# Kernel tuning notes

Measured on AMD Instinct MI355X. Metric: run time of the kernel, lower is better.

The kernel has to match this reference:

```python
"""Hybrid decoder layer with parallel head groups (Hymba-style integration).

Inputs:
  x   : (BATCH, SEQ, D_MODEL) residual stream
  mem : (BATCH, N_MEM, D_MODEL) fixed memory tokens
Output:
  (BATCH, SEQ, D_MODEL) = final RMSNorm of the residual stream after DEPTH layers.

Each layer: RMSNorm -> one combined input projection whose columns are split among
  * stick-breaking attention heads (q, k, v; strictly causal, no softmax, no positions)
  * short gated convolution channels (B, C, h; y = B * conv3(C * h), causal depthwise)
  * memory cross-attention query heads (k, v come from the RMSNorm-ed memory)
  * a SiLU gate path spanning the whole mixing width
Branch outputs are RMS-normalised per group, concatenated, multiplied by SiLU(gate) and
sent through one output projection, then added to the residual stream.
"""
import jax, jax.numpy as jnp
from jax import lax

D_MODEL = 1024
BATCH = 1
SEQ = 16384
DEPTH = 1

HEAD_DIM = 64
SB_HEADS = 8
SB_WIDTH = SB_HEADS * HEAD_DIM
CONV_GROUPS = 4
CONV_WIDTH_CH = CONV_GROUPS * HEAD_DIM
MEM_HEADS = 4
MEM_WIDTH = MEM_HEADS * HEAD_DIM
MIX_WIDTH = SB_WIDTH + CONV_WIDTH_CH + MEM_WIDTH
N_MEM = 256
CONV_K = 3
SB_BLOCK = 128
EPS = 1e-6

SPLIT_POINTS = [
    SB_WIDTH,
    2 * SB_WIDTH,
    3 * SB_WIDTH,
    3 * SB_WIDTH + CONV_WIDTH_CH,
    3 * SB_WIDTH + 2 * CONV_WIDTH_CH,
    3 * SB_WIDTH + 3 * CONV_WIDTH_CH,
    3 * SB_WIDTH + 3 * CONV_WIDTH_CH + MEM_WIDTH,
]
PROJ_WIDTH = 3 * SB_WIDTH + 3 * CONV_WIDTH_CH + MEM_WIDTH + MIX_WIDTH


def _rmsnorm(x, g):
    xf = x.astype(jnp.float32)
    y = xf * lax.rsqrt(jnp.mean(xf * xf, axis=-1, keepdims=True) + EPS)
    return (y * g.astype(jnp.float32)).astype(x.dtype)


def _stick_breaking_attention(q, k, v):
    """q, k, v: (B, T, H, Dh). A[t,s] = sigmoid(z_ts) * prod_{s<j<t} (1 - sigmoid(z_tj)), s < t."""
    b, t, h, dh = q.shape
    nblk = t // SB_BLOCK
    scale = dh ** -0.5
    key_pos = jnp.arange(t)
    q_blocks = q.reshape(b, nblk, SB_BLOCK, h, dh).transpose(1, 0, 2, 3, 4)
    starts = jnp.arange(nblk) * SB_BLOCK

    def block(args):
        q_blk, start = args
        q_pos = start + jnp.arange(SB_BLOCK)
        z = jnp.einsum('bqhd,bkhd->bhqk', q_blk, k,
                       preferred_element_type=jnp.float32) * scale
        before = key_pos[None, :] < q_pos[:, None]
        log_not = jnp.where(before, jax.nn.log_sigmoid(-z), 0.0)
        suffix = lax.cumsum(log_not, axis=3, reverse=True) - log_not
        w = jnp.where(before, jnp.exp(jax.nn.log_sigmoid(z) + suffix), 0.0)
        return jnp.einsum('bhqk,bkhd->bqhd', w.astype(v.dtype), v)

    out = lax.map(block, (q_blocks, starts))
    return out.transpose(1, 0, 2, 3, 4).reshape(b, t, h, dh)


def _causal_depthwise_conv(u, w, bias):
    """u: (B,T,C); w: (CONV_K, C); out[t] = sum_i w[i] * u[t - (CONV_K-1) + i] + bias."""
    c = u.shape[-1]
    y = lax.conv_general_dilated(
        u, w[:, None, :].astype(u.dtype), window_strides=(1,),
        padding=[(CONV_K - 1, 0)], dimension_numbers=('NWC', 'WIO', 'NWC'),
        feature_group_count=c)
    return y + bias.astype(u.dtype)


def _memory_attention(q, mk, mv):
    """q: (B,T,H,Dh); mk, mv: (B,M,H,Dh). Softmax cross-attention over memory tokens."""
    s = jnp.einsum('bthd,bmhd->bhtm', q, mk,
                   preferred_element_type=jnp.float32) * (q.shape[-1] ** -0.5)
    p = jax.nn.softmax(s, axis=-1)
    return jnp.einsum('bhtm,bmhd->bthd', p.astype(mv.dtype), mv)


def setup_inputs(seed: int = 0) -> dict:
    key = jax.random.key(seed)
    ks = jax.random.split(key, 14)
    f32 = jnp.float32
    x = jax.random.normal(ks[0], (BATCH, SEQ, D_MODEL), f32)
    mem = jax.random.normal(ks[1], (BATCH, N_MEM, D_MODEL), f32)
    g_in = 1.0 + 0.02 * jax.random.normal(ks[2], (DEPTH, D_MODEL), f32)
    w_in = jax.random.normal(ks[3], (DEPTH, D_MODEL, PROJ_WIDTH), f32) * D_MODEL ** -0.5
    conv_w = jax.random.normal(ks[4], (DEPTH, CONV_K, CONV_WIDTH_CH), f32) * CONV_K ** -0.5
    conv_b = 0.01 * jax.random.normal(ks[5], (DEPTH, CONV_WIDTH_CH), f32)
    g_mem = 1.0 + 0.02 * jax.random.normal(ks[6], (DEPTH, D_MODEL), f32)
    w_mem_kv = jax.random.normal(ks[7], (DEPTH, D_MODEL, 2 * MEM_WIDTH), f32) * D_MODEL ** -0.5
    g_sb_out = 1.0 + 0.02 * jax.random.normal(ks[8], (DEPTH, SB_WIDTH), f32)
    g_conv_out = 1.0 + 0.02 * jax.random.normal(ks[9], (DEPTH, CONV_WIDTH_CH), f32)
    g_mem_out = 1.0 + 0.02 * jax.random.normal(ks[10], (DEPTH, MEM_WIDTH), f32)
    w_out = jax.random.normal(ks[11], (DEPTH, MIX_WIDTH, D_MODEL), f32) * MIX_WIDTH ** -0.5
    g_final = 1.0 + 0.02 * jax.random.normal(ks[12], (D_MODEL,), f32)
    return {"x": x, "mem": mem, "g_in": g_in, "w_in": w_in, "conv_w": conv_w,
            "conv_b": conv_b, "g_mem": g_mem, "w_mem_kv": w_mem_kv,
            "g_sb_out": g_sb_out, "g_conv_out": g_conv_out, "g_mem_out": g_mem_out,
            "w_out": w_out, "g_final": g_final}


def reference(x, mem, g_in, w_in, conv_w, conv_b, g_mem, w_mem_kv,
              g_sb_out, g_conv_out, g_mem_out, w_out, g_final):
    b, t, _ = x.shape
    for l in range(DEPTH):
        h = _rmsnorm(x, g_in[l])
        proj = h @ w_in[l]
        q_sb, k_sb, v_sb, u_c, b_c, c_c, q_mem, gate = jnp.split(proj, SPLIT_POINTS, axis=-1)

        y_sb = _stick_breaking_attention(
            q_sb.reshape(b, t, SB_HEADS, HEAD_DIM),
            k_sb.reshape(b, t, SB_HEADS, HEAD_DIM),
            v_sb.reshape(b, t, SB_HEADS, HEAD_DIM)).reshape(b, t, SB_WIDTH)

        y_conv = b_c * _causal_depthwise_conv(c_c * u_c, conv_w[l], conv_b[l])

        m = _rmsnorm(mem, g_mem[l])
        mk, mv = jnp.split(m @ w_mem_kv[l], 2, axis=-1)
        nm = mem.shape[1]
        y_mem = _memory_attention(
            q_mem.reshape(b, t, MEM_HEADS, HEAD_DIM),
            mk.reshape(b, nm, MEM_HEADS, HEAD_DIM),
            mv.reshape(b, nm, MEM_HEADS, HEAD_DIM)).reshape(b, t, MEM_WIDTH)

        y = jnp.concatenate([_rmsnorm(y_sb, g_sb_out[l]),
                             _rmsnorm(y_conv, g_conv_out[l]),
                             _rmsnorm(y_mem, g_mem_out[l])], axis=-1)
        x = x + (y * jax.nn.silu(gate)) @ w_out[l]
    return _rmsnorm(x, g_final)
```

## Files before the change

### kernel.hip

```cpp
#include <hip/hip_runtime.h>
#include <hip/hip_cooperative_groups.h>
#include <cstdio>
namespace cg = cooperative_groups;

#ifndef COOP
#define COOP 1
#endif
#ifndef PROBE_DUP
#define PROBE_DUP -1
#endif

#define LAS __attribute__((address_space(3)))
typedef unsigned short bf16_t;
typedef short bf16x8 __attribute__((ext_vector_type(8)));
typedef short s16x4 __attribute__((ext_vector_type(4)));
typedef float f32x4 __attribute__((ext_vector_type(4)));
typedef float f32x2 __attribute__((ext_vector_type(2)));
typedef float f32x16 __attribute__((ext_vector_type(16)));
typedef unsigned u32x4 __attribute__((ext_vector_type(4)));
typedef unsigned u32x2 __attribute__((ext_vector_type(2)));
typedef __bf16 bf2_t __attribute__((ext_vector_type(2)));
#define DI __device__ __forceinline__

constexpr int T = 16384, D = 1024, PROJ = 3584, NMEM = 256;
constexpr float EPS = 1e-6f;
constexpr float QSCALE = 0.125f * 1.4426950408889634f;
constexpr float SB_STOP_F = 0x1p-48f;
constexpr int XCD_BAR_WORDS_C = 3456;
constexpr int LDS_MAIN = 4096 + 64 * 2048;

constexpr size_t OPS_ROWS = 16384 + 256 + 3584 + 512;
constexpr size_t WS_OPS = 0;
constexpr size_t WS_WOUT = WS_OPS + OPS_ROWS * 2048;
constexpr size_t WS_QK = WS_WOUT + (size_t)1024 * 2048;
constexpr size_t WS_VT = WS_QK + (size_t)T * 2048;
constexpr size_t WS_R = WS_VT + (size_t)512 * T * 2;
constexpr size_t WS_MK = WS_R + (size_t)T * 4096;
constexpr size_t WS_MVT = WS_MK + (size_t)256 * 512;
constexpr size_t WS_Y = WS_OPS;
constexpr size_t WS_SSQ = WS_MVT + (size_t)256 * 512;
constexpr size_t WS_BAR = WS_SSQ + (size_t)4 * T * 4;
constexpr size_t WS_PCNT = WS_BAR + (size_t)XCD_BAR_WORDS_C * 4;
constexpr size_t WS_END = WS_PCNT + (size_t)64 * 256;

struct Params {
    const float *x, *mem, *g_in, *w_in, *conv_w, *conv_b, *g_mem, *w_kv, *g_sb, *g_conv, *g_memo, *w_out, *g_final;
    float* out;
    unsigned char* ws;
};

DI unsigned pk_bf16(float lo, float hi) { f32x2 v = {lo, hi}; bf2_t b = __builtin_convertvector(v, bf2_t); return __builtin_bit_cast(unsigned, b); }
DI float bf_lo(unsigned u) { return __uint_as_float(u << 16); }
DI float bf_hi(unsigned u) { return __uint_as_float(u & 0xffff0000u); }
DI float wave_sum(float v) { v += __shfl_xor(v, 32); v += __shfl_xor(v, 16); v += __shfl_xor(v, 8); v += __shfl_xor(v, 4); v += __shfl_xor(v, 2); v += __shfl_xor(v, 1); return v; }
DI float silu(float x) { return x * __builtin_amdgcn_rcpf(1.0f + __builtin_amdgcn_exp2f(-1.4426950408889634f * x)); }
#define MFMA32(a, b, c) __builtin_amdgcn_mfma_f32_32x32x16_bf16((a), (b), (c), 0, 0, 0)

#define XB_TMO      128
#define XB_XCNT(j)  (256  + 64 * (j))
#define XB_XSUB(j)  (1280 + 64 * (j))
#define XB_XGEN(j)  (2304 + 64 * (j))
#define XB_TOP      3328
#define XB_TOPGEN   3392
#define XCD_BAR_WORDS 3456
#define XB_SPIN_CAP (1u << 18)
DI unsigned xb_ld(unsigned* p)              { return __hip_atomic_load(p, __ATOMIC_RELAXED, __HIP_MEMORY_SCOPE_AGENT); }
DI unsigned xb_add(unsigned* p, unsigned v) { return __hip_atomic_fetch_add(p, v, __ATOMIC_RELAXED, __HIP_MEMORY_SCOPE_AGENT); }
DI unsigned xb_xcc_id() { return (unsigned)__builtin_amdgcn_s_getreg((3 << 11) | 20) & 0xFu; }
#define XB_SPIN(cond, bar) do { unsigned _sp = 0; while (cond) { __builtin_amdgcn_s_sleep(1); \
    if ((++_sp & 255u) == 0u) { if (xb_ld(&(bar)[XB_TMO])) break; if (_sp > XB_SPIN_CAP) { atomicAdd(&(bar)[XB_TMO], 1u); break; } } } } while (0)
struct XcdBarrier { unsigned* bar; unsigned x; volatile LAS unsigned* st; };
DI XcdBarrier xcd_barrier_post(unsigned* bar, volatile LAS unsigned* st) {
    XcdBarrier b; b.bar = bar; b.x = xb_xcc_id(); b.st = st;
    if (threadIdx.x == 0) (void)xb_add(&bar[XB_XCNT(b.x)], 1u);
    return b;
}
DI void xcd_barrier_complete(unsigned* bar, unsigned x, unsigned& nloc, unsigned& nx) {
    const unsigned G = gridDim.x * gridDim.y * gridDim.z;
    unsigned sum, cnt, mine, sp = 0u;
    for (;;) {
        sum = 0u; cnt = 0u; mine = 0u;
#pragma unroll
        for (unsigned j = 0; j < 16; ++j) { const unsigned c = xb_ld(&bar[XB_XCNT(j)]); sum += c; cnt += (c > 0u) ? 1u : 0u; mine = (j == x) ? c : mine; }
        if (sum == G) break;
        __builtin_amdgcn_s_sleep(1);
        if ((++sp & 255u) == 0u) { if (xb_ld(&bar[XB_TMO])) break; if (sp > XB_SPIN_CAP) { atomicAdd(&bar[XB_TMO], 1u); break; } }
    }
    nloc = mine > 0u ? mine : 1u; nx = cnt > 0u ? cnt : 1u;
}
struct NoHook { DI void operator()() const {} };
template <class Hook = NoHook> DI void xcd_barrier(const XcdBarrier& b, const Hook& hook = Hook()) {
    asm volatile("s_waitcnt vmcnt(0)" ::: "memory");
    __syncthreads();
    if (threadIdx.x >= 64) hook();
    if (threadIdx.x == 0) {
        unsigned* bar = b.bar;
        __builtin_amdgcn_s_waitcnt(0);
        unsigned nloc = b.st[0], nx = b.st[1];
        if (nloc == 0u) { xcd_barrier_complete(bar, b.x, nloc, nx); b.st[0] = nloc; b.st[1] = nx; }
        const unsigned old = xb_add(&bar[XB_XSUB(b.x)], 1u);
        const unsigned gen = old / nloc;
        if (old + 1u == (gen + 1u) * nloc) {
            __builtin_amdgcn_fence(__ATOMIC_RELEASE, "agent");
            asm volatile("s_waitcnt vmcnt(0)" ::: "memory");
            const unsigned og = xb_add(&bar[XB_TOP], 1u);
            const unsigned tg = og / nx;
            if (og + 1u == (tg + 1u) * nx) xb_add(&bar[XB_TOPGEN], 1u);
            else XB_SPIN(xb_ld(&bar[XB_TOPGEN]) == tg, bar);
            __builtin_amdgcn_fence(__ATOMIC_ACQUIRE, "agent");
            xb_add(&bar[XB_XGEN(b.x)], 1u);
            asm volatile("s_waitcnt vmcnt(0)" ::: "memory");
        } else {
            XB_SPIN(xb_ld(&bar[XB_XGEN(b.x)]) == gen, bar);
            __builtin_amdgcn_fence(__ATOMIC_ACQUIRE, "agent");
            asm volatile("s_waitcnt vmcnt(0)" ::: "memory");
        }
    }
    __syncthreads();
    if (threadIdx.x < 64) hook();
}

DI void prep_row(const f32x4 (&v)[4], const f32x4 (&gg)[4], bf16_t* dst, int lane) {
    float ss = 0.f;
#pragma unroll
    for (int j = 0; j < 4; ++j) ss += (v[j][0] * v[j][0] + v[j][1] * v[j][1]) + (v[j][2] * v[j][2] + v[j][3] * v[j][3]);
    ss = wave_sum(ss);
    const float rs = rsqrtf(ss * (1.0f / 1024.0f) + EPS);
#pragma unroll
    for (int j = 0; j < 4; ++j) {
        u32x2 w; w.x = pk_bf16(v[j][0] * rs * gg[j][0], v[j][1] * rs * gg[j][1]); w.y = pk_bf16(v[j][2] * rs * gg[j][2], v[j][3] * rs * gg[j][3]);
        *(u32x2*)(dst + 256 * j + 4 * lane) = w; }
}
DI void prep_phase(const Params& p, unsigned char* lds) {
    int tid = threadIdx.x; asm volatile("" : "+v"(tid));
    const int wid = tid >> 6, lane = tid & 63;
    bf16_t* ops = (bf16_t*)(p.ws + WS_OPS);
    float* tile = (float*)lds;
    for (int si = blockIdx.x; si < 256; si += gridDim.x) {
        const int kt = si >> 4, ns = si & 15;
        const int row = tid >> 3, c = (tid & 7) * 8;
        f32x4 la[5], lb[5];
#pragma unroll
        for (int j = 0; j < 5; ++j) { const int ti = ns * 5 + j; const float* src; int N, nt;
            if (ti < 56) { src = p.w_in; N = PROJ; nt = ti; } else if (ti < 72) { src = p.w_out; N = 1024; nt = ti - 56; } else { src = p.w_kv; N = 512; nt = ti - 72; }
            const float* sp = src + (size_t)(kt * 64 + row) * N + nt * 64 + c; la[j] = *(const f32x4*)sp; lb[j] = *(const f32x4*)(sp + 4); }
#pragma unroll
        for (int j = 0; j < 5; ++j) { float* tp = tile + j * (64 * 65) + row * 65 + c;
#pragma unroll
            for (int i = 0; i < 4; ++i) { tp[i] = la[j][i]; tp[4 + i] = lb[j][i]; } }
        __syncthreads();
        const int n = tid >> 3, kc = (tid & 7) * 8;
#pragma unroll
        for (int j = 0; j < 5; ++j) { const int ti = ns * 5 + j; bf16_t* dst; int nt;
            if (ti < 56) { dst = ops + (size_t)16640 * 1024; nt = ti; } else if (ti < 72) { dst = (bf16_t*)(p.ws + WS_WOUT); nt = ti - 56; } else { dst = ops + (size_t)20224 * 1024; nt = ti - 72; }
            const float* tp = tile + j * (64 * 65) + n; float v[8];
#pragma unroll
            for (int i = 0; i < 8; ++i) v[i] = tp[(kc + i) * 65];
            u32x4 w; w.x = pk_bf16(v[0], v[1]); w.y = pk_bf16(v[2], v[3]); w.z = pk_bf16(v[4], v[5]); w.w = pk_bf16(v[6], v[7]);
            *(u32x4*)(dst + (size_t)(nt * 64 + n) * 1024 + kt * 64 + kc) = w; }
        __syncthreads();
    }
    const int nw = gridDim.x * 8, gw = blockIdx.x * 8 + wid;
    {
        f32x4 gg[4];
#pragma unroll
        for (int j = 0; j < 4; ++j) gg[j] = *(const f32x4*)(p.g_in + 256 * j + 4 * lane);
        for (int row = gw; row < T; row += 2 * nw) {
            const int rowB = row + nw; const bool hasB = rowB < T; const int rb = hasB ? rowB : row;
            const float* srcA = p.x + (size_t)row * D; const float* srcB = p.x + (size_t)rb * D;
            f32x4 va[4], vb[4];
#pragma unroll
            for (int j = 0; j < 4; ++j) va[j] = *(const f32x4*)(srcA + 256 * j + 4 * lane);
#pragma unroll
            for (int j = 0; j < 4; ++j) vb[j] = *(const f32x4*)(srcB + 256 * j + 4 * lane);
            __builtin_amdgcn_sched_barrier(0);
            prep_row(va, gg, ops + (size_t)row * 1024, lane);
            if (hasB) prep_row(vb, gg, ops + (size_t)rb * 1024, lane);
        }
    }
    if (gw < NMEM) {
        f32x4 gg[4], va[4];
#pragma unroll
// ... 21 lines not shown
        const int xcd = L & 7, off = L >> 3, wgid = xcd * 112 + off;
        const int vpm = xcd * 8 + ((wgid % 112) & 7), vpn = (wgid % 112) >> 3;
        if (vpn < 4) { u.pm = vpm; u.pn = 65 + vpn; u.kind = 0; u.om = vpm; u.on = vpn; }
        else if (vpn < 6) { u.pm = 65 + vpn; u.pn = vpm; u.kind = 1; u.om = vpn - 4; u.on = vpm; }
        else { u.pm = vpm; u.pn = 65 + vpn; u.kind = 2; u.om = vpm; u.on = vpn - 6; }
        return true;
    }
};
struct OutOrder {
    int G, c;
    DI bool next(int i, Unit& u) const {
        const int L = i * G + c;
        if (L >= 256) return false;
        const int xcd = L & 7, off = L >> 3;
        u.pm = xcd * 8 + (off & 7); u.pn = off >> 3; u.kind = 0; u.om = u.pm; u.on = u.pn; return true;
    }
};

struct EpiProj {
    static constexpr bool PERM = true, AFTER_DRAIN = false;
    bf16_t *qk, *vt, *r, *mk, *mvt;
    DI void operator()(const f32x4 (&acc)[2][2][4][2], const Unit& u, int wr, int wc, int fr, int fq) const {
        bf16_t* base; int ldc; float sc = 1.0f;
        if (u.kind == 0) { base = qk; ldc = 1024; if (u.on < 2) sc = QSCALE; }
        else if (u.kind == 1) { base = vt; ldc = T; }
        else if (u.kind == 2) { base = r; ldc = 2048; if (u.on == 3) sc = QSCALE; }
        else if (u.kind == 3) { base = mk; ldc = 256; }
        else { base = mvt; ldc = 256; }
        const int row0 = u.om * BM + wr * 64 + fr, col0 = u.on * BM + wc * 32 + 8 * fq;
#pragma unroll
        for (int ai = 0; ai < 2; ++ai)
#pragma unroll
            for (int m = 0; m < 4; ++m) { bf16_t* rowp = base + (size_t)(row0 + ai * HALF + m * 16) * ldc + col0;
#pragma unroll
                for (int bj = 0; bj < 2; ++bj) { const f32x4 v0 = acc[ai][bj][m][0] * sc, v1 = acc[ai][bj][m][1] * sc;
                    u32x4 w; w.x = pk_bf16(v0[0], v0[1]); w.y = pk_bf16(v0[2], v0[3]); w.z = pk_bf16(v1[0], v1[1]); w.w = pk_bf16(v1[2], v1[3]);
                    *(u32x4*)(rowp + bj * HALF) = w; } }
    }
};

template <bool FUSE_SYNC> struct EpiFinal {
    static constexpr bool PERM = false, AFTER_DRAIN = true;
    const float* x; const float* gf; float* out; float* ssq; XcdBarrier xb; unsigned* pcnt;
    DI void load_x(f32x4 (&acc)[2][2][4][2], const Unit& u, int tid) const {
        const int wid = tid >> 6, lane = tid & 63, wr = wid >> 2, wc = wid & 3, fr = lane & 15, fq = lane >> 4;
        const int row0 = u.pm * BM + wr * 64 + fr, col0 = u.pn * BM + wc * 32 + 4 * fq;
#pragma unroll
        for (int ai = 0; ai < 2; ++ai)
#pragma unroll
            for (int m = 0; m < 4; ++m) { const float* xr = x + (size_t)(row0 + ai * HALF + m * 16) * D + col0;
#pragma unroll
                for (int bj = 0; bj < 2; ++bj)
#pragma unroll
                    for (int n = 0; n < 2; ++n) acc[ai][bj][m][n] = *(const f32x4*)(xr + bj * HALF + n * 16); }
    }
    DI void fused(f32x4 (&acc)[2][2][4][2], const Unit& u, int wr, int wc, int fr, int fq, LAS unsigned char* lds, int wid, int lane) const {
        LAS float* P = (LAS float*)lds;
        const int row0 = u.pm * BM + wr * 64 + fr, col0 = u.pn * BM + wc * 32 + 4 * fq;
#pragma unroll
        for (int ai = 0; ai < 2; ++ai)
#pragma unroll
            for (int m = 0; m < 4; ++m) { float s = 0.f;
#pragma unroll
                for (int bj = 0; bj < 2; ++bj)
#pragma unroll
                    for (int n = 0; n < 2; ++n) { const f32x4 a = acc[ai][bj][m][n]; s += (a[0] * a[0] + a[1] * a[1]) + (a[2] * a[2] + a[3] * a[3]); }
                s += __shfl_xor(s, 16); s += __shfl_xor(s, 32);
                if (fq == 0) P[(ai * HALF + wr * 64 + m * 16 + fr) * 4 + wc] = s; }
        __syncthreads();
        if constexpr (!FUSE_SYNC) { if (wid * 64 + lane < 256) { const int rr = wid * 64 + lane; const float s = (P[rr * 4 + 0] + P[rr * 4 + 1]) + (P[rr * 4 + 2] + P[rr * 4 + 3]); ssq[(size_t)u.pn * T + u.pm * BM + rr] = s; } }
        if constexpr (FUSE_SYNC) {
            unsigned* slots = (unsigned*)ssq; unsigned* cnt = pcnt + 64 * u.pm;
            if (wid < 4) { const int rr = wid * 64 + lane; const float s = (P[rr * 4 + 0] + P[rr * 4 + 1]) + (P[rr * 4 + 2] + P[rr * 4 + 3]);
                __hip_atomic_store(slots + (size_t)u.pn * T + u.pm * BM + rr, __float_as_uint(s), __ATOMIC_RELAXED, __HIP_MEMORY_SCOPE_AGENT);
                asm volatile("s_waitcnt vmcnt(0)" ::: "memory");
                if (lane == 0) __hip_atomic_fetch_add(cnt, 1u, __ATOMIC_RELAXED, __HIP_MEMORY_SCOPE_AGENT); }
            if (wid == 0) {
                unsigned polls = 0;
                while ((unsigned)__builtin_amdgcn_readfirstlane(__hip_atomic_load(cnt, __ATOMIC_RELAXED, __HIP_MEMORY_SCOPE_AGENT)) < 16u) { if (++polls > (1u << 20)) break; __builtin_amdgcn_s_sleep(1); }
                __builtin_amdgcn_fence(__ATOMIC_ACQUIRE, "agent");
            }
            asm volatile("s_waitcnt vmcnt(0) lgkmcnt(0)" ::: "memory"); __builtin_amdgcn_s_barrier(); asm volatile("" ::: "memory");
            float rs[2][4]; f32x4 gv[2][2];
            if (wid < 4) {
                const int rr = wid * 64 + lane; const unsigned* sp = slots + u.pm * BM + rr;
                const float tot = (__uint_as_float(__hip_atomic_load(sp, __ATOMIC_RELAXED, __HIP_MEMORY_SCOPE_AGENT)) + __uint_as_float(__hip_atomic_load(sp + T, __ATOMIC_RELAXED, __HIP_MEMORY_SCOPE_AGENT)))
                                + (__uint_as_float(__hip_atomic_load(sp + 2 * T, __ATOMIC_RELAXED, __HIP_MEMORY_SCOPE_AGENT)) + __uint_as_float(__hip_atomic_load(sp + 3 * T, __ATOMIC_RELAXED, __HIP_MEMORY_SCOPE_AGENT)));
                P[rr] = rsqrtf(tot * (1.0f / 1024.0f) + EPS); }
            __syncthreads();
#pragma unroll
            for (int ai = 0; ai < 2; ++ai)
#pragma unroll
                for (int m = 0; m < 4; ++m) rs[ai][m] = P[ai * HALF + wr * 64 + m * 16 + fr];
#pragma unroll
            for (int bj = 0; bj < 2; ++bj)
#pragma unroll
                for (int n = 0; n < 2; ++n) gv[bj][n] = *(const f32x4*)(gf + col0 + bj * HALF + n * 16);
#pragma unroll
            for (int ai = 0; ai < 2; ++ai)
#pragma unroll
                for (int m = 0; m < 4; ++m) { float* orow = out + (size_t)(row0 + ai * HALF + m * 16) * D + col0;
#pragma unroll
                    for (int bj = 0; bj < 2; ++bj)
#pragma unroll
                        for (int n = 0; n < 2; ++n) *(f32x4*)(orow + bj * HALF + n * 16) = acc[ai][bj][m][n] * rs[ai][m] * gv[bj][n]; }
        } else {
#pragma unroll
            for (int ai = 0; ai < 2; ++ai)
#pragma unroll
                for (int m = 0; m < 4; ++m) { float* orow = out + (size_t)(row0 + ai * HALF + m * 16) * D + col0;
#pragma unroll
                    for (int bj = 0; bj < 2; ++bj)
#pragma unroll
                        for (int n = 0; n < 2; ++n) *(f32x4*)(orow + bj * HALF + n * 16) = acc[ai][bj][m][n]; }
        }
    }
    DI void operator()(const f32x4 (&)[2][2][4][2], const Unit&, int, int, int, int) const {}
};

template <class Epi, class Sched, bool ALIGN_EPI = false, bool SP2 = true>
DI void gemm_phase(LAS unsigned char* lds, const Gemm g, const Sched& S, const Epi& E, f32x4 (&acc)[2][2][4][2]) {
    int tid = threadIdx.x; asm volatile("" : "+v"(tid));
    const int wid = __builtin_amdgcn_readfirstlane(tid >> 6), lane = tid & 63, wr = wid >> 2, wc = wid & 3, fr = lane & 15, fq = lane >> 4;
    const int K = g.K, nt = K / BK;
    unsigned voffA[2], voffB[2];
#pragma unroll
    for (int i = 0; i < 2; ++i) { int R, C; stage_rc(tid * 16 + i * 8192, R, C); const int Rb = Epi::PERM ? ((R & ~31) + perm32(R & 31)) : R;
        voffA[i] = (unsigned)(R * K + C) * 2u; voffB[i] = (unsigned)(Rb * K + C) * 2u; }
    const size_t kstep = (size_t)(BK * 2);
    const size_t hstep = (size_t)HALF * K * 2;
    const size_t tstep = 2 * hstep;
    const unsigned ldsw = (unsigned)wid * 1024u;
    const int aoff = lds_byte(wr * 64 + fr, fq * 8), boff = lds_byte(wc * 32 + fr, fq * 8);
#define PG8_SA(b, h) (((b) * 2 + (h)) * HTB)
#define PG8_SB(b, h) ((4 + (b) * 2 + (h)) * HTB)
#define PG8_STAGE(bufoff, gbase, voff) do { _Pragma("unroll") for (int _i = 0; _i < 2; ++_i) \
        __builtin_amdgcn_global_load_lds((const unsigned*)((const char*)(gbase) + (voff)[_i]), (LAS unsigned*)(lds + (bufoff) + ldsw + _i * 8192), 16, 0, 0); } while (0)
#define PG8_LDA(dst, b, h) do { _Pragma("unroll") for (int m = 0; m < 4; ++m) _Pragma("unroll") for (int k = 0; k < 2; ++k) dst[m][k] = *(const LAS bf16x8*)(lds + PG8_SA(b, h) + aoff + m * 2048 + k * 1024); } while (0)
#define PG8_LDB(dst, b, h) do { _Pragma("unroll") for (int n = 0; n < 2; ++n) _Pragma("unroll") for (int k = 0; k < 2; ++k) dst[n][k] = *(const LAS bf16x8*)(lds + PG8_SB(b, h) + boff + n * 2048 + k * 1024); } while (0)
#define PG8_MMA(ai, bj, At, Bt) do { __builtin_amdgcn_s_setprio(1); _Pragma("unroll") for (int m = 0; m < 4; ++m) _Pragma("unroll") for (int n = 0; n < 2; ++n) _Pragma("unroll") for (int k = 0; k < 2; ++k) \
        acc[ai][bj][m][n] = __builtin_amdgcn_mfma_f32_16x16x32_bf16(Bt[n][k], At[m][k], acc[ai][bj][m][n], 0, 0, 0); __builtin_amdgcn_s_setprio(0); } while (0)
#define PG8_WAIT_V(n) asm volatile("s_waitcnt vmcnt(" #n ")" ::: "memory")
#define PG8_WAIT_L(n) asm volatile("s_waitcnt lgkmcnt(" #n ")" ::: "memory")
#define PG8_BAR __builtin_amdgcn_s_barrier()
#define PG8_SCHED __builtin_amdgcn_sched_barrier(0)
    Unit cur, nxt; int ui = 0;
    if (!S.next(0, cur)) return;
    bf16x8 At[4][2], B0[2][2], B1[2][2];
    const char* cA = (const char*)g.A + (size_t)cur.pm * tstep; const char* cB = (const char*)g.Bt + (size_t)cur.pn * tstep;
    if constexpr (SP2) {
        PG8_STAGE(PG8_SB(0, 0), cB, voffB); PG8_STAGE(PG8_SB(0, 1), cB + hstep, voffB); PG8_STAGE(PG8_SA(0, 0), cA, voffA); PG8_STAGE(PG8_SA(0, 1), cA + hstep, voffA);
        if (wr == 1) PG8_BAR;
        PG8_WAIT_V(2); PG8_BAR;
        PG8_STAGE(PG8_SB(1, 0), cB + kstep, voffB); PG8_STAGE(PG8_SA(1, 0), cA + kstep, voffA); PG8_STAGE(PG8_SB(1, 1), cB + hstep + kstep, voffB);
        PG8_WAIT_V(6); PG8_BAR;
    } else {
        PG8_STAGE(PG8_SB(0, 0), cB, voffB); PG8_STAGE(PG8_SA(0, 0), cA, voffA); PG8_STAGE(PG8_SB(0, 1), cB + hstep, voffB); PG8_STAGE(PG8_SA(0, 1), cA + hstep, voffA);
        if (wr == 1) PG8_BAR;
        PG8_WAIT_V(4); PG8_BAR;
        PG8_STAGE(PG8_SB(1, 0), cB + kstep, voffB); PG8_STAGE(PG8_SA(1, 0), cA + kstep, voffA); PG8_STAGE(PG8_SB(1, 1), cB + hstep + kstep, voffB);
        PG8_WAIT_V(6); PG8_BAR;
    }
    for (;;) {
        const bool has_next = S.next(ui + 1, nxt);
        const char* nA = has_next ? (const char*)g.A + (size_t)nxt.pm * tstep : cA; const char* nB = has_next ? (const char*)g.Bt + (size_t)nxt.pn * tstep : cB;
        for (int t = 0; t < nt; t += 2) {
            const bool last = (t == nt - 2);
            const char* a1 = cA + (size_t)(t + 1) * kstep;
            const char* a2 = last ? nA : cA + (size_t)(t + 2) * kstep; const char* b2 = last ? nB : cB + (size_t)(t + 2) * kstep;
            const char* a3 = a2 + kstep; const char* b3 = b2 + kstep;
            if constexpr (SP2) {
            PG8_LDB(B0, 0, 0); PG8_LDB(B1, 0, 1); PG8_SCHED; PG8_LDA(At, 0, 0); PG8_STAGE(PG8_SA(1, 1), a1 + hstep, voffA);
            PG8_WAIT_V(8); PG8_WAIT_L(0); PG8_BAR; PG8_MMA(0, 0, At, B0); PG8_MMA(0, 1, At, B1); PG8_BAR; PG8_SCHED;
            PG8_LDA(At, 0, 1); PG8_STAGE(PG8_SB(0, 0), b2, voffB); PG8_STAGE(PG8_SB(0, 1), b2 + hstep, voffB); PG8_STAGE(PG8_SA(0, 0), a2, voffA);
            PG8_WAIT_V(8); PG8_WAIT_L(0); PG8_BAR; PG8_MMA(1, 0, At, B0); PG8_MMA(1, 1, At, B1); PG8_BAR; PG8_SCHED;
            PG8_LDB(B0, 1, 0); PG8_LDB(B1, 1, 1); PG8_SCHED; PG8_LDA(At, 1, 0); PG8_STAGE(PG8_SA(0, 1), a2 + hstep, voffA);
// ... 72 lines not shown
    for (int s = 0; s < 2; ++s) { const bf16x8 pf = pack8(w, s); o0 = MFMA32(f.v[0][s], pf, o0); o1 = MFMA32(f.v[1][s], pf, o1); }
}
DI f32x16 qk_mma(const KFrag& f, const bf16x8 (&qf)[4]) {
    f32x16 st;
#pragma unroll
    for (int i = 0; i < 16; ++i) st[i] = 0.f;
#pragma unroll
    for (int s = 0; s < 4; ++s) st = MFMA32(f.k[s], qf[s], st);
    return st;
}

template <bool DIAG> DI void sb_tile(const KFrag& kf, const VFrag& vf, const bf16x8 (&qf)[4], float& F, f32x16& o0, f32x16& o1, int r, int hh) {
    const f32x16 st = qk_mma(kf, qf);
    f32x16 w; float M[2];
#pragma unroll
    for (int run = 0; run < 2; ++run) {
        float E = 1.f;
#pragma unroll
        for (int e = 7; e >= 0; --e) { const int i = 8 * run + e;
            const float ex = __builtin_amdgcn_exp2f(__builtin_fminf(st[i], 100.f));
            float sc = __builtin_amdgcn_rcpf(1.0f + ex), beta = ex * sc;
            if (DIAG) { if (e + 8 * hh + 16 * run >= r) { sc = 1.f; beta = 0.f; } }
            w[i] = beta * E; E *= sc; }
        M[run] = E;
    }
    const float P0 = __shfl_xor(M[0], 32), P1 = __shfl_xor(M[1], 32);
    const float off1 = F * (hh == 0 ? P1 : 1.f);
    const float off0 = F * (M[1] * P1) * (hh == 0 ? P0 : 1.f);
    F = F * (M[0] * P0) * (M[1] * P1);
#pragma unroll
    for (int i = 0; i < 16; ++i) w[i] *= (i < 8 ? off0 : off1);
    pv_mma(vf, w, o0, o1);
}
DI void mem_tile(const KFrag& kf, const VFrag& vf, const bf16x8 (&qf)[4], float& mx, float& lsum, f32x16& m0, f32x16& m1) {
    const f32x16 st = qk_mma(kf, qf);
    float tm = st[0];
#pragma unroll
    for (int i = 1; i < 16; ++i) tm = __builtin_fmaxf(tm, st[i]);
    tm = __builtin_fmaxf(tm, __shfl_xor(tm, 32));
    const float nm = __builtin_fmaxf(mx, tm), alpha = __builtin_amdgcn_exp2f(mx - nm); mx = nm;
    f32x16 w; float ps = 0.f;
#pragma unroll
    for (int i = 0; i < 16; ++i) { w[i] = __builtin_amdgcn_exp2f(st[i] - nm); ps += w[i]; }
    lsum = lsum * alpha + ps;
#pragma unroll
    for (int i = 0; i < 16; ++i) { m0[i] *= alpha; m1[i] *= alpha; }
    pv_mma(vf, w, m0, m1);
}
DI int gate_off(int tr, int ch) { return tr * 2048 + (ch >> 9) * 1024 + ((((ch & 511) >> 3) ^ (tr & 15)) << 4) + (ch & 7) * 2; }
DI void store_head(const f32x16& o0, const f32x16& o1, float rs, const unsigned char* gl, int tr, int ch0, const float* gs, bf16_t* yp) {
    u32x2 gt[8]; f32x4 gv[8];
#pragma unroll
    for (int q = 0; q < 8; ++q) { const int d = 32 * (q >> 2) + 8 * (q & 3); gt[q] = *(const u32x2*)(gl + gate_off(tr, ch0 + d)); gv[q] = *(const f32x4*)(gs + d); }
#pragma unroll
    for (int q = 0; q < 8; ++q) { const int d = 32 * (q >> 2) + 8 * (q & 3), g = q & 3;
        const f32x16& o = (q >> 2) ? o1 : o0;
        u32x2 w; w.x = pk_bf16(o[4 * g + 0] * rs * gv[q][0] * silu(bf_lo(gt[q].x)), o[4 * g + 1] * rs * gv[q][1] * silu(bf_hi(gt[q].x)));
        w.y = pk_bf16(o[4 * g + 2] * rs * gv[q][2] * silu(bf_lo(gt[q].y)), o[4 * g + 3] * rs * gv[q][3] * silu(bf_hi(gt[q].y)));
        *(u32x2*)(yp + d) = w; }
}
DI float ssq32(const f32x16& a, const f32x16& b) {
    float ss = 0.f;
#pragma unroll
    for (int i = 0; i < 16; ++i) ss += a[i] * a[i] + b[i] * b[i];
    return ss + __shfl_xor(ss, 32);
}
struct ConvW { f32x4 w0a, w0b, w1a, w1b, w2a, w2b, ba, bb; };
DI void conv_tok(const ConvW& cw, const bf16_t* RR, int t, int ch, float (&y)[8]) {
    const int t1 = t >= 1 ? t - 1 : 0, t2 = t >= 2 ? t - 2 : 0;
    const float k1 = t >= 1 ? 1.f : 0.f, k2 = t >= 2 ? 1.f : 0.f;
    const bf16_t* rp0 = RR + (size_t)t * 2048 + ch; const bf16_t* rp1 = RR + (size_t)t1 * 2048 + ch; const bf16_t* rp2 = RR + (size_t)t2 * 2048 + ch;
    const u32x4 u0 = *(const u32x4*)rp0, b0 = *(const u32x4*)(rp0 + 256), c0 = *(const u32x4*)(rp0 + 512);
    const u32x4 u1 = *(const u32x4*)rp1, c1 = *(const u32x4*)(rp1 + 512), u2 = *(const u32x4*)rp2, c2 = *(const u32x4*)(rp2 + 512);
#pragma unroll
    for (int e2 = 0; e2 < 4; ++e2) {
        const int j = (2 * e2) & 3;
        const f32x4& w0 = e2 < 2 ? cw.w0a : cw.w0b; const f32x4& w1 = e2 < 2 ? cw.w1a : cw.w1b; const f32x4& w2 = e2 < 2 ? cw.w2a : cw.w2b; const f32x4& bb = e2 < 2 ? cw.ba : cw.bb;
        y[2 * e2] = bf_lo(b0[e2]) * (w0[j] * (k2 * bf_lo(u2[e2]) * bf_lo(c2[e2])) + w1[j] * (k1 * bf_lo(u1[e2]) * bf_lo(c1[e2])) + w2[j] * (bf_lo(u0[e2]) * bf_lo(c0[e2])) + bb[j]);
        y[2 * e2 + 1] = bf_hi(b0[e2]) * (w0[j + 1] * (k2 * bf_hi(u2[e2]) * bf_hi(c2[e2])) + w1[j + 1] * (k1 * bf_hi(u1[e2]) * bf_hi(c1[e2])) + w2[j + 1] * (bf_hi(u0[e2]) * bf_hi(c0[e2])) + bb[j + 1]);
    }
}
#define ZERO16(v) do { _Pragma("unroll") for (int _i = 0; _i < 16; ++_i) (v)[_i] = 0.f; } while (0)

DI void mixer_phase(const Params& p, unsigned char* ldsraw) {
    float* lf = (float*)ldsraw;
    int tid = threadIdx.x; asm volatile("" : "+v"(tid));
    const int wid = __builtin_amdgcn_readfirstlane(tid >> 6), lane = tid & 63;
    const bf16_t* QK = (const bf16_t*)(p.ws + WS_QK);
    const bf16_t* VT = (const bf16_t*)(p.ws + WS_VT);
    const bf16_t* RR = (const bf16_t*)(p.ws + WS_R);
    const bf16_t* MK = (const bf16_t*)(p.ws + WS_MK);
    const bf16_t* MVT = (const bf16_t*)(p.ws + WS_MVT);
    bf16_t* Y = (bf16_t*)(p.ws + WS_Y);
    for (int it = blockIdx.x; it < T / 64; it += gridDim.x) {
        const int item = ((it & 7) << 5) | (it >> 3);
        int ln = lane; asm volatile("" : "+v"(ln));
        const int r = ln & 31, hh = ln >> 5, pr = pi32(r);
        const int t0 = item * 64, tqA = t0 + r, tqB = tqA + 32;
        {
#pragma unroll 4
            for (int j = 0; j < 16; ++j) { const int q = wid * 16 + j, tr = q >> 1, half = q & 1;
                __builtin_amdgcn_global_load_lds((const unsigned*)(RR + (size_t)(t0 + tr) * 2048 + 1024 + half * 512 + ((ln ^ (tr & 15)) << 3)), (LAS unsigned*)((LAS unsigned char*)ldsraw + 4096 + tr * 2048 + half * 1024), 16, 0, 0); }
        }
        const unsigned char* gl = ldsraw + 4096;
        {
            f32x16 oA0, oA1, oB0, oB1; ZERO16(oA0); ZERO16(oA1); ZERO16(oB0); ZERO16(oB1);
            bf16x8 qfA[4], qfB[4];
            { const bf16_t* qp = QK + (size_t)tqA * 1024 + 64 * wid + 8 * hh;
#pragma unroll
              for (int s = 0; s < 4; ++s) { qfA[s] = *(const bf16x8*)(qp + 16 * s); qfB[s] = *(const bf16x8*)(qp + 32 * 1024 + 16 * s); } }
            const bf16_t* kb = QK + (size_t)pr * 1024 + 512 + 64 * wid + 8 * hh;
            const bf16_t* vb = VT + (size_t)(64 * wid + r) * T + 8 * hh;
            float FA = 1.f, FB = 1.f;
            KFrag kc, kn; VFrag vc, vn;
            load_k(kc, kb + (size_t)(t0 + 32) * 1024); load_v(vc, vb + t0 + 32, T); load_k(kn, kb + (size_t)t0 * 1024); load_v(vn, vb + t0, T);
            sb_tile<true>(kc, vc, qfB, FB, oB0, oB1, r, hh);
            kc = kn; vc = vn;
            int key0 = t0 - 32;
            if (key0 >= 0) { load_k(kn, kb + (size_t)key0 * 1024); load_v(vn, vb + key0, T); }
            sb_tile<true>(kc, vc, qfA, FA, oA0, oA1, r, hh);
            sb_tile<false>(kc, vc, qfB, FB, oB0, oB1, r, hh);
#pragma unroll 1
            while (key0 >= 0) {
                const bool actA = __builtin_amdgcn_ballot_w64(FA >= SB_STOP_F) != 0ull, actB = __builtin_amdgcn_ballot_w64(FB >= SB_STOP_F) != 0ull;
                if (!actA && !actB) break;
                kc = kn; vc = vn;
                if (key0 >= 32) { load_k(kn, kb + (size_t)(key0 - 32) * 1024); load_v(vn, vb + key0 - 32, T); }
                if (actA) sb_tile<false>(kc, vc, qfA, FA, oA0, oA1, r, hh);
                if (actB) sb_tile<false>(kc, vc, qfB, FB, oB0, oB1, r, hh);
                key0 -= 32;
            }
            const float sA = ssq32(oA0, oA1), sB = ssq32(oB0, oB1);
            if (hh == 0) { lf[wid * 32 + r] = sA; lf[256 + wid * 32 + r] = sB; }
            asm volatile("s_waitcnt vmcnt(0)" ::: "memory");
            __syncthreads();
            float totA = 0.f, totB = 0.f;
#pragma unroll
            for (int w8 = 0; w8 < 8; ++w8) { totA += lf[w8 * 32 + r]; totB += lf[256 + w8 * 32 + r]; }
            const float* gs = p.g_sb + 64 * wid + 4 * hh;
            store_head(oA0, oA1, rsqrtf(totA * (1.0f / 512.0f) + EPS), gl, r, 64 * wid + 4 * hh, gs, Y + (size_t)tqA * 1024 + 64 * wid + 4 * hh);
            store_head(oB0, oB1, rsqrtf(totB * (1.0f / 512.0f) + EPS), gl, r + 32, 64 * wid + 4 * hh, gs, Y + (size_t)tqB * 1024 + 64 * wid + 4 * hh);
        }
        {
            f32x16 a0, a1, b0, b1; ZERO16(a0); ZERO16(a1); ZERO16(b0); ZERO16(b1);
            if (wid < 4) {
                bf16x8 qfA[4], qfB[4];
                { const bf16_t* qp = RR + (size_t)tqA * 2048 + 768 + 64 * wid + 8 * hh;
#pragma unroll
                  for (int s = 0; s < 4; ++s) { qfA[s] = *(const bf16x8*)(qp + 16 * s); qfB[s] = *(const bf16x8*)(qp + 32 * 2048 + 16 * s); } }
                const bf16_t* kb = MK + (size_t)pr * 256 + 64 * wid + 8 * hh;
                const bf16_t* vb = MVT + (size_t)(64 * wid + r) * 256 + 8 * hh;
                float mxA = -1e30f, lsA = 0.f, mxB = -1e30f, lsB = 0.f;
                KFrag kc, kn; VFrag vc, vn;
                load_k(kc, kb); load_v(vc, vb, 256);
#pragma unroll 1
                for (int mt = 0; mt < 8; ++mt) {
                    const int nx = mt < 7 ? mt + 1 : 7;
                    load_k(kn, kb + (size_t)(32 * nx) * 256); load_v(vn, vb + 32 * nx, 256);
                    mem_tile(kc, vc, qfA, mxA, lsA, a0, a1);
                    mem_tile(kc, vc, qfB, mxB, lsB, b0, b1);
                    kc = kn; vc = vn;
                }
                lsA += __shfl_xor(lsA, 32); lsB += __shfl_xor(lsB, 32);
                const float iA = 1.0f / lsA, iB = 1.0f / lsB;
#pragma unroll
                for (int i = 0; i < 16; ++i) { a0[i] *= iA; a1[i] *= iA; b0[i] *= iB; b1[i] *= iB; }
                const float sA = ssq32(a0, a1), sB = ssq32(b0, b1);
                if (hh == 0) { lf[512 + wid * 32 + r] = sA; lf[640 + wid * 32 + r] = sB; }
            } else {
                const int cgp = wid - 4, chunk = ln & 7, trow = ln >> 3, ch = 64 * cgp + 8 * chunk;
                ConvW cw; { const float* wp = p.conv_w + ch; const float* bp = p.conv_b + ch;
                    cw.w0a = *(const f32x4*)wp; cw.w0b = *(const f32x4*)(wp + 4); cw.w1a = *(const f32x4*)(wp + 256); cw.w1b = *(const f32x4*)(wp + 260);
                    cw.w2a = *(const f32x4*)(wp + 512); cw.w2b = *(const f32x4*)(wp + 516); cw.ba = *(const f32x4*)bp; cw.bb = *(const f32x4*)(bp + 4); }
#pragma unroll
                for (int j = 0; j < 8; ++j) {
                    float y[8]; conv_tok(cw, RR, t0 + trow + 8 * j, ch, y);
                    float ss = 0.f;
#pragma unroll
                    for (int e = 0; e < 8; ++e) ss += y[e] * y[e];
                    ss += __shfl_xor(ss, 1); ss += __shfl_xor(ss, 2); ss += __shfl_xor(ss, 4);
                    const int tk = trow + 8 * j;
                    if (chunk == 0) lf[768 + 128 * (tk >> 5) + cgp * 32 + (tk & 31)] = ss;
                    f32x16& dst = (j < 2) ? a0 : (j < 4) ? a1 : (j < 6) ? b0 : b1;
#pragma unroll
                    for (int e = 0; e < 8; ++e) dst[(j & 1) * 8 + e] = y[e];
                    if ((j & 3) == 3) __builtin_amdgcn_sched_barrier(0);
                }
            }
            __syncthreads();
            if (wid < 4) {
                const float totA = (lf[512 + r] + lf[544 + r]) + (lf[576 + r] + lf[608 + r]), totB = (lf[640 + r] + lf[672 + r]) + (lf[704 + r] + lf[736 + r]);
                const float* gs = p.g_memo + 64 * wid + 4 * hh;
                store_head(a0, a1, rsqrtf(totA * (1.0f / 256.0f) + EPS), gl, r, 768 + 64 * wid + 4 * hh, gs, Y + (size_t)tqA * 1024 + 768 + 64 * wid + 4 * hh);
                store_head(b0, b1, rsqrtf(totB * (1.0f / 256.0f) + EPS), gl, r + 32, 768 + 64 * wid + 4 * hh, gs, Y + (size_t)tqB * 1024 + 768 + 64 * wid + 4 * hh);
            } else {
                const int cgp = wid - 4, chunk = ln & 7, trow = ln >> 3, ch = 64 * cgp + 8 * chunk;
                const f32x4 ga = *(const f32x4*)(p.g_conv + ch), gb = *(const f32x4*)(p.g_conv + ch + 4);
                u32x4 gt[8]; float rsv[8];
#pragma unroll
                for (int j = 0; j < 8; ++j) { const int tk = trow + 8 * j; const float* lp = lf + 768 + 128 * (tk >> 5) + (tk & 31);
                    rsv[j] = rsqrtf(((lp[0] + lp[32]) + (lp[64] + lp[96])) * (1.0f / 256.0f) + EPS);
                    gt[j] = *(const u32x4*)(gl + gate_off(tk, 512 + ch)); }
#pragma unroll
                for (int j = 0; j < 8; ++j) { const int tk = trow + 8 * j;
                    const f32x16& o = (j < 2) ? a0 : (j < 4) ? a1 : (j < 6) ? b0 : b1; const int b8 = (j & 1) * 8; const float rs = rsv[j];
                    u32x4 w; w.x = pk_bf16(o[b8 + 0] * rs * ga[0] * silu(bf_lo(gt[j].x)), o[b8 + 1] * rs * ga[1] * silu(bf_hi(gt[j].x)));
                    w.y = pk_bf16(o[b8 + 2] * rs * ga[2] * silu(bf_lo(gt[j].y)), o[b8 + 3] * rs * ga[3] * silu(bf_hi(gt[j].y)));
                    w.z = pk_bf16(o[b8 + 4] * rs * gb[0] * silu(bf_lo(gt[j].z)), o[b8 + 5] * rs * gb[1] * silu(bf_hi(gt[j].z)));
                    w.w = pk_bf16(o[b8 + 6] * rs * gb[2] * silu(bf_lo(gt[j].w)), o[b8 + 7] * rs * gb[3] * silu(bf_hi(gt[j].w)));
                    *(u32x4*)(Y + (size_t)(t0 + tk) * 1024 + 512 + ch) = w; }
            }
        }
        __syncthreads();
    }
}

DI void finalnorm_phase(const Params& p) {
    const float* ssq = (const float*)(p.ws + WS_SSQ);
    const int wid = threadIdx.x >> 6, lane = threadIdx.x & 63;
    for (int row = blockIdx.x * 8 + wid; row < T; row += gridDim.x * 8) {
        const float tot = (ssq[row] + ssq[T + row]) + (ssq[2 * T + row] + ssq[3 * T + row]);
        const float rs = rsqrtf(tot * (1.0f / 1024.0f) + EPS);
        float* o = p.out + (size_t)row * D;
#pragma unroll
        for (int j = 0; j < 4; ++j) { f32x4 v = *(f32x4*)(o + 256 * j + 4 * lane); const f32x4 g = *(const f32x4*)(p.g_final + 256 * j + 4 * lane); *(f32x4*)(o + 256 * j + 4 * lane) = v * rs * g; }
    }
}

#define ZERO_ACC(acc) do { _Pragma("unroll") for (int _a = 0; _a < 2; ++_a) _Pragma("unroll") for (int _b = 0; _b < 2; ++_b) _Pragma("unroll") for (int _m = 0; _m < 4; ++_m) _Pragma("unroll") for (int _n = 0; _n < 2; ++_n) \
    (acc)[_a][_b][_m][_n] = (f32x4){0.f, 0.f, 0.f, 0.f}; } while (0)
template <int PH> __global__ void __launch_bounds__(512, 2) fwd(Params p) {
    extern __shared__ __attribute__((aligned(16))) unsigned char lds[];
    XcdBarrier xb{};
    if (PH < 0) {
        if (p.ws == nullptr) cg::this_grid().sync();
        volatile LAS unsigned* st = (volatile LAS unsigned*)((LAS unsigned char*)lds + LDS_MAIN);
        if (threadIdx.x == 0) { st[0] = 0u; st[1] = 0u; }
        __syncthreads();
        xb = xcd_barrier_post((unsigned*)(p.ws + WS_BAR), st);
    }
    if (PH < 0 || PH == 0) prep_phase(p, lds);
#if PROBE_DUP == 0
    if (PH < 0) { xcd_barrier(xb); prep_phase(p, lds); }
#endif
    if (PH < 0) xcd_barrier(xb);
    if (PH < 0 || PH == 1) {
        pg8::Gemm g; g.A = (const bf16_t*)(p.ws + WS_OPS); g.Bt = g.A; g.K = 1024;
        pg8::ProjOrder S; S.G = gridDim.x; S.c = blockIdx.x;
        pg8::EpiProj E; E.qk = (bf16_t*)(p.ws + WS_QK); E.vt = (bf16_t*)(p.ws + WS_VT); E.r = (bf16_t*)(p.ws + WS_R); E.mk = (bf16_t*)(p.ws + WS_MK); E.mvt = (bf16_t*)(p.ws + WS_MVT);
        f32x4 acc[2][2][4][2]; ZERO_ACC(acc);
        pg8::gemm_phase<pg8::EpiProj, pg8::ProjOrder, true>((LAS unsigned char*)lds, g, S, E, acc);
    }
    if (PH < 0) xcd_barrier(xb);
    if (PH < 0 || PH == 2) mixer_phase(p, lds);
#if PROBE_DUP == 2
    if (PH < 0) { xcd_barrier(xb); mixer_phase(p, lds); }
#endif
    if (PH < 0 || PH == 3) {
        pg8::Gemm g; g.A = (const bf16_t*)(p.ws + WS_Y); g.Bt = (const bf16_t*)(p.ws + WS_WOUT); g.K = 1024;
        pg8::OutOrder S; S.G = gridDim.x; S.c = blockIdx.x;
        pg8::EpiFinal<(PH < 0)> E; E.x = p.x; E.gf = p.g_final; E.out = p.out; E.ssq = (float*)(p.ws + WS_SSQ); E.xb = xb; E.pcnt = (unsigned*)(p.ws + WS_PCNT);
        f32x4 acc[2][2][4][2];
        pg8::Unit u0; const bool has = S.next(0, u0);
        int tid = threadIdx.x; asm volatile("" : "+v"(tid));
        auto hook = [&]() { if (has) E.load_x(acc, u0, tid); };
        if (PH < 0) xcd_barrier(xb, hook); else hook();
        pg8::gemm_phase<pg8::EpiFinal<(PH < 0)>, pg8::OutOrder>((LAS unsigned char*)lds, g, S, E, acc);
    }
    if (PH == 4) finalnorm_phase(p);
}

extern "C" void kernel_launch(void* const* d_in, const int* in_sizes, int n_in, void* d_out, int out_size, void* d_ws, size_t ws_size, hipStream_t stream) {
    constexpr int LDS_BYTES = LDS_MAIN + 16;
    static int ready = 0;
    if (!ready) {
        if (n_in != 13 || ws_size < WS_END) { fprintf(stderr, "kernel_launch: unexpected inputs (n_in %d, ws %zu < %zu)\n", n_in, ws_size, (size_t)WS_END); ready = -1; return; }
        (void)hipFuncSetAttribute((const void*)fwd<-1>, hipFuncAttributeMaxDynamicSharedMemorySize, LDS_BYTES);
        (void)hipFuncSetAttribute((const void*)fwd<0>, hipFuncAttributeMaxDynamicSharedMemorySize, LDS_BYTES);
        (void)hipFuncSetAttribute((const void*)fwd<1>, hipFuncAttributeMaxDynamicSharedMemorySize, LDS_BYTES);
        (void)hipFuncSetAttribute((const void*)fwd<2>, hipFuncAttributeMaxDynamicSharedMemorySize, LDS_BYTES);
        (void)hipFuncSetAttribute((const void*)fwd<3>, hipFuncAttributeMaxDynamicSharedMemorySize, LDS_BYTES);
        (void)hipFuncSetAttribute((const void*)fwd<4>, hipFuncAttributeMaxDynamicSharedMemorySize, LDS_BYTES);
        ready = 1;
    }
    if (ready < 0) return;
    Params p{};
    p.x = (const float*)d_in[0]; p.mem = (const float*)d_in[1]; p.g_in = (const float*)d_in[2]; p.w_in = (const float*)d_in[3]; p.conv_w = (const float*)d_in[4];
    p.conv_b = (const float*)d_in[5]; p.g_mem = (const float*)d_in[6]; p.w_kv = (const float*)d_in[7]; p.g_sb = (const float*)d_in[8]; p.g_conv = (const float*)d_in[9];
    p.g_memo = (const float*)d_in[10]; p.w_out = (const float*)d_in[11]; p.g_final = (const float*)d_in[12];
    p.out = (float*)d_out; p.ws = (unsigned char*)d_ws;
    const int grid = 256;
#if COOP
    (void)hipMemsetAsync((unsigned char*)d_ws + WS_BAR, 0, (size_t)XCD_BAR_WORDS * 4 + (size_t)64 * 256, stream);
    void* args[] = {&p};
    hipError_t e = hipLaunchCooperativeKernel((const void*)fwd<-1>, dim3(grid), dim3(512), args, LDS_BYTES, stream);
    if (e != hipSuccess) fprintf(stderr, "cooperative launch failed: %s\n", hipGetErrorString(e));
#else
    hipLaunchKernelGGL(fwd<0>, dim3(grid), dim3(512), LDS_BYTES, stream, p);
    hipLaunchKernelGGL(fwd<1>, dim3(grid), dim3(512), LDS_BYTES, stream, p);
    hipLaunchKernelGGL(fwd<2>, dim3(grid), dim3(512), LDS_BYTES, stream, p);
    hipLaunchKernelGGL(fwd<3>, dim3(grid), dim3(512), LDS_BYTES, stream, p);
    hipLaunchKernelGGL(fwd<4>, dim3(grid), dim3(512), LDS_BYTES, stream, p);
#endif
}
```

Measured before the change: 272.1 us.

## Remap blocks to XCD-local virtual ids and use local barrier before output GEMM

When the 256 blocks spread evenly over 8 XCDs, each block gets a virtual id built from its XCD index and its arrival order. The proj GEMM, mixer and output GEMM are all scheduled by this id, so each XCD handles a fixed subset of rows. Because the mixer output the output GEMM reads then comes from the same XCD, the grid-wide barrier before that GEMM becomes a cheaper per-XCD barrier. Separately, the final-norm epilogue reads the four partial sums of squares per row directly into registers, dropping an LDS staging step and a syncthreads. The correctness of the local barrier depends on that row-to-XCD mapping holding across phases, and the even-distribution check adds extra startup polling.

```diff
diff --git a/kernel.hip b/kernel.hip
--- a/kernel.hip
+++ b/kernel.hip
@@ -41,7 +41,8 @@
 constexpr size_t WS_SSQ = WS_MVT + (size_t)256 * 512;
 constexpr size_t WS_BAR = WS_SSQ + (size_t)4 * T * 4;
 constexpr size_t WS_PCNT = WS_BAR + (size_t)XCD_BAR_WORDS_C * 4;
-constexpr size_t WS_END = WS_PCNT + (size_t)64 * 256;
+constexpr size_t WS_LBAR = WS_PCNT + (size_t)64 * 256;
+constexpr size_t WS_END = WS_LBAR + (size_t)32 * 256;
 
 struct Params {
     const float *x, *mem, *g_in, *w_in, *conv_w, *conv_b, *g_mem, *w_kv, *g_sb, *g_conv, *g_memo, *w_out, *g_final;
@@ -72,10 +73,10 @@
 struct XcdBarrier { unsigned* bar; unsigned x; volatile LAS unsigned* st; };
 DI XcdBarrier xcd_barrier_post(unsigned* bar, volatile LAS unsigned* st) {
     XcdBarrier b; b.bar = bar; b.x = xb_xcc_id(); b.st = st;
-    if (threadIdx.x == 0) (void)xb_add(&bar[XB_XCNT(b.x)], 1u);
+    if (threadIdx.x == 0) st[3] = xb_add(&bar[XB_XCNT(b.x)], 1u);
     return b;
 }
-DI void xcd_barrier_complete(unsigned* bar, unsigned x, unsigned& nloc, unsigned& nx) {
+DI void xcd_barrier_complete(unsigned* bar, unsigned x, unsigned& nloc, unsigned& nx, unsigned& even) {
     const unsigned G = gridDim.x * gridDim.y * gridDim.z;
     unsigned sum, cnt, mine, sp = 0u;
     for (;;) {
@@ -87,6 +88,10 @@
         if ((++sp & 255u) == 0u) { if (xb_ld(&bar[XB_TMO])) break; if (sp > XB_SPIN_CAP) { atomicAdd(&bar[XB_TMO], 1u); break; } }
     }
     nloc = mine > 0u ? mine : 1u; nx = cnt > 0u ? cnt : 1u;
+    unsigned ev = (sum == G && cnt == 8u && (G & 7u) == 0u) ? 1u : 0u;
+#pragma unroll
+    for (unsigned j = 0; j < 16; ++j) { const unsigned c = xb_ld(&bar[XB_XCNT(j)]); if (c != 0u && (c != (G >> 3) || j >= 8u)) ev = 0u; }
+    even = ev;
 }
 struct NoHook { DI void operator()() const {} };
 template <class Hook = NoHook> DI void xcd_barrier(const XcdBarrier& b, const Hook& hook = Hook()) {
@@ -97,7 +102,7 @@
         unsigned* bar = b.bar;
         __builtin_amdgcn_s_waitcnt(0);
         unsigned nloc = b.st[0], nx = b.st[1];
-        if (nloc == 0u) { xcd_barrier_complete(bar, b.x, nloc, nx); b.st[0] = nloc; b.st[1] = nx; }
+        if (nloc == 0u) { unsigned even; xcd_barrier_complete(bar, b.x, nloc, nx, even); b.st[0] = nloc; b.st[1] = nx; b.st[2] = even; }
         const unsigned old = xb_add(&bar[XB_XSUB(b.x)], 1u);
         const unsigned gen = old / nloc;
         if (old + 1u == (gen + 1u) * nloc) {
@@ -285,16 +290,13 @@
             }
             asm volatile("s_waitcnt vmcnt(0) lgkmcnt(0)" ::: "memory"); __builtin_amdgcn_s_barrier(); asm volatile("" ::: "memory");
             float rs[2][4]; f32x4 gv[2][2];
-            if (wid < 4) {
-                const int rr = wid * 64 + lane; const unsigned* sp = slots + u.pm * BM + rr;
-                const float tot = (__uint_as_float(__hip_atomic_load(sp, __ATOMIC_RELAXED, __HIP_MEMORY_SCOPE_AGENT)) + __uint_as_float(__hip_atomic_load(sp + T, __ATOMIC_RELAXED, __HIP_MEMORY_SCOPE_AGENT)))
-                                + (__uint_as_float(__hip_atomic_load(sp + 2 * T, __ATOMIC_RELAXED, __HIP_MEMORY_SCOPE_AGENT)) + __uint_as_float(__hip_atomic_load(sp + 3 * T, __ATOMIC_RELAXED, __HIP_MEMORY_SCOPE_AGENT)));
-                P[rr] = rsqrtf(tot * (1.0f / 1024.0f) + EPS); }
-            __syncthreads();
 #pragma unroll
             for (int ai = 0; ai < 2; ++ai)
 #pragma unroll
-                for (int m = 0; m < 4; ++m) rs[ai][m] = P[ai * HALF + wr * 64 + m * 16 + fr];
+                for (int m = 0; m < 4; ++m) { const int row = row0 + ai * HALF + m * 16;
+                    const float tot = (__uint_as_float(__hip_atomic_load(slots + row, __ATOMIC_RELAXED, __HIP_MEMORY_SCOPE_AGENT)) + __uint_as_float(__hip_atomic_load(slots + T + row, __ATOMIC_RELAXED, __HIP_MEMORY_SCOPE_AGENT)))
+                                    + (__uint_as_float(__hip_atomic_load(slots + 2 * T + row, __ATOMIC_RELAXED, __HIP_MEMORY_SCOPE_AGENT)) + __uint_as_float(__hip_atomic_load(slots + 3 * T + row, __ATOMIC_RELAXED, __HIP_MEMORY_SCOPE_AGENT)));
+                    rs[ai][m] = rsqrtf(tot * (1.0f / 1024.0f) + EPS); }
 #pragma unroll
             for (int bj = 0; bj < 2; ++bj)
 #pragma unroll
@@ -533,7 +535,7 @@
 }
 #define ZERO16(v) do { _Pragma("unroll") for (int _i = 0; _i < 16; ++_i) (v)[_i] = 0.f; } while (0)
 
-DI void mixer_phase(const Params& p, unsigned char* ldsraw) {
+DI void mixer_phase(const Params& p, unsigned char* ldsraw, int vid) {
     float* lf = (float*)ldsraw;
     int tid = threadIdx.x; asm volatile("" : "+v"(tid));
     const int wid = __builtin_amdgcn_readfirstlane(tid >> 6), lane = tid & 63;
@@ -543,7 +545,7 @@
     const bf16_t* MK = (const bf16_t*)(p.ws + WS_MK);
     const bf16_t* MVT = (const bf16_t*)(p.ws + WS_MVT);
     bf16_t* Y = (bf16_t*)(p.ws + WS_Y);
-    for (int it = blockIdx.x; it < T / 64; it += gridDim.x) {
+    for (int it = vid; it < T / 64; it += gridDim.x) {
         const int item = ((it & 7) << 5) | (it >> 3);
         int ln = lane; asm volatile("" : "+v"(ln));
         const int r = ln & 31, hh = ln >> 5, pr = pi32(r);
@@ -678,6 +680,25 @@
     }
 }
 
+template <class Hook> DI void xcc_local_barrier(const XcdBarrier& b, unsigned* lb, const Hook& hook) {
+    asm volatile("s_waitcnt vmcnt(0)" ::: "memory");
+    __syncthreads();
+    if (threadIdx.x >= 64) hook();
+    unsigned wait = 0u;
+    if (threadIdx.x == 0) {
+        __builtin_amdgcn_s_waitcnt(0);
+        const unsigned nloc = b.st[0];
+        const unsigned old = xb_add(&lb[64 * b.x], 1u);
+        if (old + 1u == nloc) xb_add(&lb[64 * (16 + b.x)], 1u); else wait = 1u;
+    }
+    if (threadIdx.x < 64) hook();
+    if (threadIdx.x == 0) {
+        if (wait) XB_SPIN(xb_ld(&lb[64 * (16 + b.x)]) == 0u, b.bar);
+        __builtin_amdgcn_fence(__ATOMIC_ACQUIRE, "agent");
+        asm volatile("s_waitcnt vmcnt(0)" ::: "memory");
+    }
+    __syncthreads();
+}
 #define ZERO_ACC(acc) do { _Pragma("unroll") for (int _a = 0; _a < 2; ++_a) _Pragma("unroll") for (int _b = 0; _b < 2; ++_b) _Pragma("unroll") for (int _m = 0; _m < 4; ++_m) _Pragma("unroll") for (int _n = 0; _n < 2; ++_n) \
     (acc)[_a][_b][_m][_n] = (f32x4){0.f, 0.f, 0.f, 0.f}; } while (0)
 template <int PH> __global__ void __launch_bounds__(512, 2) fwd(Params p) {
@@ -686,7 +707,7 @@
     if (PH < 0) {
         if (p.ws == nullptr) cg::this_grid().sync();
         volatile LAS unsigned* st = (volatile LAS unsigned*)((LAS unsigned char*)lds + LDS_MAIN);
-        if (threadIdx.x == 0) { st[0] = 0u; st[1] = 0u; }
+        if (threadIdx.x == 0) { st[0] = 0u; st[1] = 0u; st[2] = 0u; st[3] = 0u; }
         __syncthreads();
         xb = xcd_barrier_post((unsigned*)(p.ws + WS_BAR), st);
     }
@@ -695,27 +716,29 @@
     if (PH < 0) { xcd_barrier(xb); prep_phase(p, lds); }
 #endif
     if (PH < 0) xcd_barrier(xb);
+    int vid = blockIdx.x; bool even = false;
+    if (PH < 0) { volatile LAS unsigned* st = (volatile LAS unsigned*)((LAS unsigned char*)lds + LDS_MAIN); even = st[2] != 0u; if (even) vid = (int)(xb.x + 8u * st[3]); }
     if (PH < 0 || PH == 1) {
         pg8::Gemm g; g.A = (const bf16_t*)(p.ws + WS_OPS); g.Bt = g.A; g.K = 1024;
-        pg8::ProjOrder S; S.G = gridDim.x; S.c = blockIdx.x;
+        pg8::ProjOrder S; S.G = gridDim.x; S.c = vid;
         pg8::EpiProj E; E.qk = (bf16_t*)(p.ws + WS_QK); E.vt = (bf16_t*)(p.ws + WS_VT); E.r = (bf16_t*)(p.ws + WS_R); E.mk = (bf16_t*)(p.ws + WS_MK); E.mvt = (bf16_t*)(p.ws + WS_MVT);
         f32x4 acc[2][2][4][2]; ZERO_ACC(acc);
         pg8::gemm_phase<pg8::EpiProj, pg8::ProjOrder, true>((LAS unsigned char*)lds, g, S, E, acc);
     }
     if (PH < 0) xcd_barrier(xb);
-    if (PH < 0 || PH == 2) mixer_phase(p, lds);
+    if (PH < 0 || PH == 2) mixer_phase(p, lds, vid);
 #if PROBE_DUP == 2
-    if (PH < 0) { xcd_barrier(xb); mixer_phase(p, lds); }
+    if (PH < 0) { xcd_barrier(xb); mixer_phase(p, lds, vid); }
 #endif
     if (PH < 0 || PH == 3) {
         pg8::Gemm g; g.A = (const bf16_t*)(p.ws + WS_Y); g.Bt = (const bf16_t*)(p.ws + WS_WOUT); g.K = 1024;
-        pg8::OutOrder S; S.G = gridDim.x; S.c = blockIdx.x;
+        pg8::OutOrder S; S.G = gridDim.x; S.c = vid;
         pg8::EpiFinal<(PH < 0)> E; E.x = p.x; E.gf = p.g_final; E.out = p.out; E.ssq = (float*)(p.ws + WS_SSQ); E.xb = xb; E.pcnt = (unsigned*)(p.ws + WS_PCNT);
         f32x4 acc[2][2][4][2];
         pg8::Unit u0; const bool has = S.next(0, u0);
         int tid = threadIdx.x; asm volatile("" : "+v"(tid));
         auto hook = [&]() { if (has) E.load_x(acc, u0, tid); };
-        if (PH < 0) xcd_barrier(xb, hook); else hook();
+        if (PH < 0) { if (even) xcc_local_barrier(xb, (unsigned*)(p.ws + WS_LBAR), hook); else xcd_barrier(xb, hook); } else hook();
         pg8::gemm_phase<pg8::EpiFinal<(PH < 0)>, pg8::OutOrder>((LAS unsigned char*)lds, g, S, E, acc);
     }
     if (PH == 4) finalnorm_phase(p);
@@ -742,7 +765,7 @@
     p.out = (float*)d_out; p.ws = (unsigned char*)d_ws;
     const int grid = 256;
 #if COOP
-    (void)hipMemsetAsync((unsigned char*)d_ws + WS_BAR, 0, (size_t)XCD_BAR_WORDS * 4 + (size_t)64 * 256, stream);
+    (void)hipMemsetAsync((unsigned char*)d_ws + WS_BAR, 0, (size_t)XCD_BAR_WORDS * 4 + (size_t)64 * 256 + (size_t)32 * 256, stream);
     void* args[] = {&p};
     hipError_t e = hipLaunchCooperativeKernel((const void*)fwd<-1>, dim3(grid), dim3(512), args, LDS_BYTES, stream);
     if (e != hipSuccess) fprintf(stderr, "cooperative launch failed: %s\n", hipGetErrorString(e));
```

Result: faster. 266.0 us (median of 2 runs) (-2.3%).
